# Kernel optimization log

Measured on AMD Instinct MI355X. Metric: run time of the kernel, lower is better.

The kernel has to match this reference:

```python
import math
import jax
import jax.numpy as jnp
from jax import lax
import numpy as np

D_MODEL = 1024
BATCH = 8
SEQ = 4096
DEPTH = 2

GRID_W = 64
CTX_LEN = 256
RMS_EPS = 1e-6
ROPE_THETA = 10000.0
Q_BLOCK = 128

POOL_WINDOWS = (2, 4, 8, 16)
POOL_GROUPS = 4
POOL_WIDTH = 512
POOL_GROUP_DIM = POOL_WIDTH // POOL_GROUPS

DIFF_HEADS = 4
DIFF_QK_DIM = 64
DIFF_V_DIM = 2 * DIFF_QK_DIM
DIFF_QK_WIDTH = 2 * DIFF_HEADS * DIFF_QK_DIM
DIFF_WIDTH = DIFF_HEADS * DIFF_V_DIM

MLA_HEADS = 4
MLA_Q_RANK = 512
MLA_KV_RANK = 256
MLA_NOPE_DIM = 128
MLA_ROPE_DIM = 64
MLA_V_DIM = 128
MLA_WIDTH = MLA_HEADS * MLA_V_DIM

HG_HEADS = 4
HG_K_DIM = 128
HG_V_DIM = 128
HG_QK_WIDTH = HG_HEADS * HG_K_DIM
HG_WIDTH = HG_HEADS * HG_V_DIM
HG_CHUNK = 64

D_FF = 2816
CONV_WIDTH = 3

MIX_WIDTH = POOL_WIDTH + DIFF_WIDTH
EVEN_IN = POOL_WIDTH + 2 * DIFF_QK_WIDTH + DIFF_WIDTH
ODD_IN = MLA_Q_RANK + MLA_KV_RANK + MLA_ROPE_DIM + 3 * HG_QK_WIDTH + 2 * HG_WIDTH
N_EVEN = (DEPTH + 1) // 2
N_ODD = DEPTH // 2


def _rmsnorm(x, g):
    xf = x.astype(jnp.float32)
    y = xf * lax.rsqrt(jnp.mean(xf * xf, axis=-1, keepdims=True) + RMS_EPS)
    return (y * g.astype(jnp.float32)).astype(x.dtype)


def _modulation(cond, w, b):
    m = jax.nn.silu(cond) @ w + b
    m = m.reshape(m.shape[:-1] + (6, 1, D_MODEL))
    return jnp.moveaxis(m, -3, 0)


def _modulate(h, shift, scale):
    return h * (1 + scale) + shift


def _axial_rope_tables(n_tokens, rot_dim, dtype):
    rows = n_tokens // GRID_W
    pos_row = jnp.repeat(jnp.arange(rows), GRID_W)
    pos_col = jnp.tile(jnp.arange(GRID_W), rows)
    axis_dim = rot_dim // 2
    inv_freq = ROPE_THETA ** (-jnp.arange(0, axis_dim, 2, dtype=jnp.float32) / axis_dim)
    ang = jnp.stack([pos_row, pos_col], axis=-1).astype(jnp.float32)[..., None] * inv_freq
    return jnp.cos(ang).astype(dtype), jnp.sin(ang).astype(dtype)


def _apply_axial_rope(x, cos, sin):
    r = x.shape[-1]
    xr = x.reshape(x.shape[:-1] + (2, 2, r // 4))
    bshape = (1, cos.shape[0]) + (1,) * (x.ndim - 3) + (2, r // 4)
    cs = cos.reshape(bshape)
    sn = sin.reshape(bshape)
    x1 = xr[..., 0, :]
    x2 = xr[..., 1, :]
    out = jnp.stack([x1 * cs - x2 * sn, x2 * cs + x1 * sn], axis=-2)
    return out.reshape(x.shape)


def _query_blocks(a):
    b, n = a.shape[:2]
    return jnp.moveaxis(a.reshape((b, n // Q_BLOCK, Q_BLOCK) + a.shape[2:]), 1, 0)


def _merge_blocks(o):
    o = jnp.moveaxis(o, 0, 1)
    return o.reshape((o.shape[0], o.shape[1] * o.shape[2]) + o.shape[3:])


def _multiscale_pool(u):
    b, n, _ = u.shape
    ug = u.reshape(b, n, POOL_GROUPS, POOL_GROUP_DIM).astype(jnp.float32)
    csum = jnp.concatenate([jnp.zeros((b, 1, POOL_GROUPS, POOL_GROUP_DIM), jnp.float32),
                            jnp.cumsum(ug, axis=1)], axis=1)
    half = jnp.array(POOL_WINDOWS, jnp.int32) // 2
    t = jnp.arange(n, dtype=jnp.int32)[:, None]
    lo = jnp.clip(t - half, 0, n)
    hi = jnp.clip(t + half, 0, n)
    grp = jnp.arange(POOL_GROUPS, dtype=jnp.int32)[None, :]
    win_sum = csum[:, hi, grp] - csum[:, lo, grp]
    mean = win_sum / (hi - lo).astype(jnp.float32)[None, :, :, None]
    return (mean - ug).astype(u.dtype)


def _diff_attention(q, k, v, lam):
    scale = DIFF_QK_DIM ** -0.5

    def one(qblk):
        bsz = qblk.shape[0]
        s = jnp.einsum('bqhd,bkhd->bhqk', qblk, k).astype(jnp.float32) * scale
        p = jax.nn.softmax(s, axis=-1).reshape(bsz, DIFF_HEADS, 2, Q_BLOCK, -1)
        a = p[:, :, 0] - lam * p[:, :, 1]
        return jnp.einsum('bhqk,bkhe->bqhe', a.astype(v.dtype), v)

    return _merge_blocks(lax.map(one, _query_blocks(q)))


def _mla_attention(q_nope, q_rope, k_nope, k_rope, v):
    scale = (MLA_NOPE_DIM + MLA_ROPE_DIM) ** -0.5

    def one(blk):
        qn, qr = blk
        s = jnp.einsum('bqhd,bkhd->bhqk', qn, k_nope) + jnp.einsum('bqhr,bkr->bhqk', qr, k_rope)
        p = jax.nn.softmax(s.astype(jnp.float32) * scale, axis=-1)
        return jnp.einsum('bhqk,bkhv->bqhv', p.astype(v.dtype), v)

    return _merge_blocks(lax.map(one, (_query_blocks(q_nope), _query_blocks(q_rope))))


def _hgrn_scan(q, k, v, log_f, s0):
    b, n = q.shape[:2]
    n_chunks = n // HG_CHUNK

    def chunks(a):
        return jnp.moveaxis(a.reshape((b, n_chunks, HG_CHUNK) + a.shape[2:]), 1, 0)

    tri = jnp.tril(jnp.ones((HG_CHUNK, HG_CHUNK), bool))[None, :, :, None, None]

    def step(s, inp):
        qc, kc, vc, gc = inp
        cum = jnp.cumsum(gc, axis=1)
        o_inter = jnp.einsum('bthk,bhkv->bthv', qc * jnp.exp(cum), s)
        rel = jnp.where(tri, cum[:, :, None] - cum[:, None, :], -jnp.inf)
        scores = jnp.einsum('bthk,bshk,btshk->bhts', qc, kc, jnp.exp(rel))
        o_intra = jnp.einsum('bhts,bshv->bthv', scores, vc)
        last = cum[:, -1]
        s_new = jnp.exp(last)[..., None] * s + jnp.einsum(
            'bshk,bshv->bhkv', kc * jnp.exp(last[:, None] - cum), vc)
        return s_new, o_inter + o_intra

    s_fin, o = lax.scan(step, s0, (chunks(q), chunks(k), chunks(v), chunks(log_f)))
    return _merge_blocks(o), s_fin


def _hgrn_direction(q_c, q_l, i_c, i_l, fr_c, fr_l, lb, reverse):
    def gates(fr):
        f = lb + (1.0 - lb) * jax.nn.sigmoid(fr)
        return 1.0 - f, jnp.log(f)

    def orient(a):
        return jnp.flip(a, axis=1) if reverse else a

    k_c, lf_c = gates(fr_c)
    k_l, lf_l = gates(fr_l)
    s0 = jnp.zeros((q_l.shape[0], HG_HEADS, HG_K_DIM, HG_V_DIM), jnp.float32)
    o_c, s_c = _hgrn_scan(orient(q_c), orient(k_c), orient(i_c), orient(lf_c), s0)
    o_l, _ = _hgrn_scan(orient(q_l), orient(k_l), orient(i_l), orient(lf_l), s_c)
    return orient(o_c), orient(o_l)


def _even_mixer(h_c, h_l, w_in, pool_w, pool_scale, lam_vec, subln, w_out, lam_init, cos, sin, need_ctx):
    lam_vec = lam_vec.astype(jnp.float32)
    lam = (jnp.exp(jnp.sum(lam_vec[0] * lam_vec[1])) - jnp.exp(jnp.sum(lam_vec[2] * lam_vec[3]))
           + lam_init)
    split_at = [POOL_WIDTH, POOL_WIDTH + DIFF_QK_WIDTH, POOL_WIDTH + 2 * DIFF_QK_WIDTH]

    def project(h):
        b, n = h.shape[:2]
        u, q, k, v = jnp.split(h @ w_in, split_at, axis=-1)
        return (u, q.reshape(b, n, 2 * DIFF_HEADS, DIFF_QK_DIM), k.reshape(b, n, 2 * DIFF_HEADS, DIFF_QK_DIM),
                v.reshape(b, n, DIFF_HEADS, DIFF_V_DIM))

    def pool_branch(u):
        b, n = u.shape[:2]
        d = _multiscale_pool(u).reshape(b, n, POOL_GROUPS, POOL_GROUP_DIM)
        y = jnp.einsum('blgc,gcd->blgd', d, pool_w).reshape(b, n, POOL_WIDTH)
        return y * pool_scale

    def diff_branch(q, k, v):
        b, n = q.shape[:2]
        o = _diff_attention(q, k, v, lam)
        return (_rmsnorm(o, subln) * (1.0 - lam_init)).reshape(b, n, DIFF_WIDTH)

    u_c, q_c, k_c, v_c = project(h_c)
    u_l, q_l, k_l, v_l = project(h_l)
    q_l = _apply_axial_rope(q_l, cos, sin)
    k_l = _apply_axial_rope(k_l, cos, sin)
    k_all = jnp.concatenate([k_c, k_l], axis=1)
    v_all = jnp.concatenate([v_c, v_l], axis=1)
    y_l = jnp.concatenate([pool_branch(u_l), diff_branch(q_l, k_all, v_all)], axis=-1) @ w_out
    y_c = None
    if need_ctx:
        y_c = jnp.concatenate([pool_branch(u_c), diff_branch(q_c, k_c, v_c)], axis=-1) @ w_out
    return y_c, y_l


def _odd_mixer(h_c, h_l, w_in, q_norm, w_uq, kv_norm, w_ukv, hg_norm, lbs, w_out, cos, sin, need_ctx):
    split_at = np.cumsum([MLA_Q_RANK, MLA_KV_RANK, MLA_ROPE_DIM, HG_QK_WIDTH, HG_QK_WIDTH,
                          HG_QK_WIDTH, HG_WIDTH]).tolist()

    def project(h):
        b, n = h.shape[:2]
        cq, ckv, kr, hq, hf_fwd, hf_bwd, hi, hg = jnp.split(h @ w_in, split_at, axis=-1)
        q = (_rmsnorm(cq, q_norm) @ w_uq).reshape(b, n, MLA_HEADS, MLA_NOPE_DIM + MLA_ROPE_DIM)
        kv = (_rmsnorm(ckv, kv_norm) @ w_ukv).reshape(b, n, MLA_HEADS, MLA_NOPE_DIM + MLA_V_DIM)
        ks = (b, n, HG_HEADS, HG_K_DIM)
        vs = (b, n, HG_HEADS, HG_V_DIM)
        hgrn = (jax.nn.silu(hq).reshape(ks).astype(jnp.float32), hf_fwd.reshape(ks).astype(jnp.float32),
                hf_bwd.reshape(ks).astype(jnp.float32), hi.reshape(vs).astype(jnp.float32), hg.reshape(vs))
        return (q[..., :MLA_NOPE_DIM], q[..., MLA_NOPE_DIM:], kv[..., :MLA_NOPE_DIM],
                kv[..., MLA_NOPE_DIM:], kr, hgrn)

    qn_c, qr_c, kn_c, v_c, kr_c, hg_c = project(h_c)
    qn_l, qr_l, kn_l, v_l, kr_l, hg_l = project(h_l)
    qr_l = _apply_axial_rope(qr_l, cos, sin)
    kr_l = _apply_axial_rope(kr_l, cos, sin)
    mla_l = _mla_attention(qn_l, qr_l, jnp.concatenate([kn_c, kn_l], axis=1),
                           jnp.concatenate([kr_c, kr_l], axis=1), jnp.concatenate([v_c, v_l], axis=1))

    oc_f, ol_f = _hgrn_direction(hg_c[0], hg_l[0], hg_c[3], hg_l[3], hg_c[1], hg_l[1],
                                 lbs[0].reshape(HG_HEADS, HG_K_DIM), False)
    oc_b, ol_b = _hgrn_direction(hg_c[0], hg_l[0], hg_c[3], hg_l[3], hg_c[2], hg_l[2],
                                 lbs[1].reshape(HG_HEADS, HG_K_DIM), True)

    def hgrn_readout(o, gate):
        b, n = gate.shape[:2]
        return (_rmsnorm(o.astype(gate.dtype), hg_norm) * jax.nn.silu(gate)).reshape(b, n, HG_WIDTH)

    def merge(mla, hg_out):
        b, n = mla.shape[:2]
        return jnp.concatenate([mla.reshape(b, n, MLA_WIDTH), hg_out], axis=-1) @ w_out

    y_l = merge(mla_l, hgrn_readout(ol_f + ol_b, hg_l[4]))
    y_c = None
    if need_ctx:
# ... rest of the reference not shown
```

## Files before the change

kernel.hip:

```cpp
#include <hip/hip_runtime.h>
#include <hip/hip_fp16.h>
#include <hip/hip_cooperative_groups.h>
#include <cstdio>
#include <cstdint>
namespace cg = cooperative_groups;

#define DI __device__ __forceinline__
typedef unsigned short u16;
typedef __attribute__((ext_vector_type(8))) short bf16x8;
typedef __attribute__((ext_vector_type(16))) float f32x16;
typedef __attribute__((ext_vector_type(4))) unsigned u32x4;
typedef __attribute__((ext_vector_type(2))) unsigned u32x2;

constexpr int D = 1024, NB = 8, SEQ = 4096, CTX = 256, LT = 4352, M = NB * LT, DFF = 2816;
constexpr float EPS = 1e-6f;
constexpr float LOG2E = 1.4426950408889634f;
constexpr float QS_DIFF = 0.125f * LOG2E;
constexpr float QS_MLA = 0.07216878364870323f * LOG2E;
constexpr int NTHR = 256;

constexpr size_t SZ_WT_OUT = 2ull * 1024 * 1024 * 2;
constexpr size_t SZ_WT_F1 = 5632ull * 1024 * 2;
constexpr size_t SZ_WT_F2 = 1024ull * 2816 * 2;
constexpr size_t SZ_WT_EV = 2048ull * 1024 * 2;
// ... 230 lines not shown
struct RowInfo { int b, pos, mi; bool lat; };
DI RowInfo row_info(int r) {
  RowInfo ri;
  ri.b = r / LT; ri.pos = r - ri.b * LT; ri.lat = ri.pos >= CTX; ri.mi = ri.lat ? ri.b : 8;
  return ri;
}
DI size_t resid_off(const RowInfo& ri) {
  return ri.lat ? ((size_t)ri.b * SEQ + (ri.pos - CTX)) * 1024 : ((size_t)ri.b * CTX + ri.pos) * 1024;
}

DI void norm_mod_row(const float* __restrict__ x, const float* __restrict__ g, const float* __restrict__ sh,
                     const float* __restrict__ sc, u16* __restrict__ hrow, int lane) {
  float4 v[4];
  float ss = 0.f;
#pragma unroll
  for (int i = 0; i < 4; ++i) {
    v[i] = *(const float4*)(x + i * 256 + lane * 4);
    ss += v[i].x * v[i].x + v[i].y * v[i].y + v[i].z * v[i].z + v[i].w * v[i].w;
  }
  ss = wave_sum(ss);
  const float rstd = rsqrtf(ss * (1.f / 1024.f) + EPS);
#pragma unroll
  for (int i = 0; i < 4; ++i) {
    int c = i * 256 + lane * 4;
    float4 gg = *(const float4*)(g + c), s1 = *(const float4*)(sh + c), s2 = *(const float4*)(sc + c);
    u32x2 o;
    o[0] = pk2(v[i].x * rstd * gg.x * (1.f + s2.x) + s1.x, v[i].y * rstd * gg.y * (1.f + s2.y) + s1.y);
    o[1] = pk2(v[i].z * rstd * gg.z * (1.f + s2.z) + s1.z, v[i].w * rstd * gg.w * (1.f + s2.w) + s1.w);
    *(u32x2*)(hrow + c) = o;
  }
}

template <bool NEXT>
DI void resid_row(const u16* __restrict__ y, const float* xs, float* xd, const float* __restrict__ gate,
                  const float* __restrict__ ny, const float* __restrict__ nx, const float* __restrict__ sh,
                  const float* __restrict__ sc, u16* __restrict__ hrow, int lane) {
  float4 v[4];
  float ss = 0.f;
#pragma unroll
  for (int i = 0; i < 4; ++i) {
    u32x2 yy = *(const u32x2*)(y + i * 256 + lane * 4);
    v[i].x = bflo(yy[0]); v[i].y = bfhi(yy[0]); v[i].z = bflo(yy[1]); v[i].w = bfhi(yy[1]);
    ss += v[i].x * v[i].x + v[i].y * v[i].y + v[i].z * v[i].z + v[i].w * v[i].w;
  }
  ss = wave_sum(ss);
  const float rstd = rsqrtf(ss * (1.f / 1024.f) + EPS);
  float ss2 = 0.f;
#pragma unroll
  for (int i = 0; i < 4; ++i) {
    int c = i * 256 + lane * 4;
    float4 xv = *(const float4*)(xs + c), gt = *(const float4*)(gate + c), nn = *(const float4*)(ny + c);
    float4 o;
    o.x = xv.x + gt.x * (v[i].x * rstd * nn.x); o.y = xv.y + gt.y * (v[i].y * rstd * nn.y);
    o.z = xv.z + gt.z * (v[i].z * rstd * nn.z); o.w = xv.w + gt.w * (v[i].w * rstd * nn.w);
    *(float4*)(xd + c) = o;
    v[i] = o;
    ss2 += o.x * o.x + o.y * o.y + o.z * o.z + o.w * o.w;
  }
  if (NEXT) {
    ss2 = wave_sum(ss2);
    const float rstd2 = rsqrtf(ss2 * (1.f / 1024.f) + EPS);
#pragma unroll
    for (int i = 0; i < 4; ++i) {
      int c = i * 256 + lane * 4;
      float4 gg = *(const float4*)(nx + c), s1 = *(const float4*)(sh + c), s2 = *(const float4*)(sc + c);
      u32x2 o;
      o[0] = pk2(v[i].x * rstd2 * gg.x * (1.f + s2.x) + s1.x, v[i].y * rstd2 * gg.y * (1.f + s2.y) + s1.y);
      o[1] = pk2(v[i].z * rstd2 * gg.z * (1.f + s2.z) + s1.z, v[i].w * rstd2 * gg.w * (1.f + s2.w) + s1.w);
      *(u32x2*)(hrow + c) = o;
    }
  }
}

enum { EPI_F32 = 0, EPI_IN0, EPI_IN1, EPI_FFN1, EPI_UQ, EPI_UKV, EPI_POOL };

struct EpiArgs {
  float* outf;
  int layer;
  int seg_lo, seg_hi;
  int aux;
};

DI void mma_ktile(const u16* As, const u16* Bs, f32x16 (&acc)[2][2], int wm, int wn, int r, int h) {
#pragma unroll
  for (int ks = 0; ks < 4; ++ks) {
    bf16x8 a[2], b[2];
#pragma unroll
    for (int i = 0; i < 2; ++i) a[i] = *(const bf16x8*)(As + (wm * 64 + i * 32 + r) * LDT + ks * 16 + h * 8);
#pragma unroll
    for (int j = 0; j < 2; ++j) b[j] = *(const bf16x8*)(Bs + (wn * 64 + j * 32 + r) * LDT + ks * 16 + h * 8);
#pragma unroll
    for (int i = 0; i < 2; ++i)
#pragma unroll
      for (int j = 0; j < 2; ++j) acc[i][j] = MFMA32(a[i], b[j], acc[i][j]);
  }
}

DI void acc_to_lds(float* Ct, f32x16 (&acc)[2][2], int wm, int wn, int r, int h) {
#pragma unroll
  for (int i = 0; i < 2; ++i)
#pragma unroll
    for (int j = 0; j < 2; ++j)
#pragma unroll
      for (int g = 0; g < 16; ++g)
        Ct[(wm * 64 + i * 32 + crow(g, h)) * CLD + wn * 64 + j * 32 + r] = acc[i][j][g];
}

DI void rope8(float* v, const float* Ct_row, int cc8, int d, int n, const Bufs& B) {
  const int axis = d >> 5, pa = axis ? (n & 63) : (n >> 6), f0 = d & 15;
  const bool first = (d & 16) == 0;
  const int pc = first ? cc8 + 16 : cc8 - 16;
  const float4 c0 = *(const float4*)(B.ropec_() + pa * 16 + f0), c1 = *(const float4*)(B.ropec_() + pa * 16 + f0 + 4);
  const float4 s0 = *(const float4*)(B.ropes_() + pa * 16 + f0), s1 = *(const float4*)(B.ropes_() + pa * 16 + f0 + 4);
  const float4 x0 = *(const float4*)(Ct_row + pc), x1 = *(const float4*)(Ct_row + pc + 4);
  const float cs[8] = {c0.x, c0.y, c0.z, c0.w, c1.x, c1.y, c1.z, c1.w};
  const float sn[8] = {s0.x, s0.y, s0.z, s0.w, s1.x, s1.y, s1.z, s1.w};
  const float xp[8] = {x0.x, x0.y, x0.z, x0.w, x1.x, x1.y, x1.z, x1.w};
#pragma unroll
  for (int e = 0; e < 8; ++e) v[e] = first ? v[e] * cs[e] - xp[e] * sn[e] : v[e] * cs[e] + xp[e] * sn[e];
}

DI void ld8(float* v, const float* src) {
  const float4 a = *(const float4*)src, b = *(const float4*)(src + 4);
  v[0] = a.x; v[1] = a.y; v[2] = a.z; v[3] = a.w; v[4] = b.x; v[5] = b.y; v[6] = b.z; v[7] = b.w;
}

template <int EPI>
DI void epilogue(const Params& p, const Bufs& B, const float* Ct, const float* rowss, int rowbase, int n0,
                 const EpiArgs& ea) {
  const int tid = otid();
  if (EPI == EPI_F32) {
#pragma unroll 1
    for (int it = 0; it < 8; ++it) {
      int id = it * 256 + tid, i = id >> 4, cc = id & 15;
      float v[8];
      ld8(v, Ct + i * CLD + cc * 8);
      *(u32x4*)((u16*)ea.outf + (size_t)(rowbase + i) * 1024 + n0 + cc * 8) = pack8(v);
    }
  } else if (EPI == EPI_POOL) {
#pragma unroll 1
    for (int it = 0; it < 8; ++it) {
      int id = it * 256 + tid, i = id >> 4, cc = id & 15;
      float v[8];
#pragma unroll
      for (int e = 0; e < 8; ++e) v[e] = Ct[i * CLD + cc * 8 + e] * p.in[15][ea.aux * 128 + cc * 8 + e];
      *(u32x4*)(B.MIX0_() + (size_t)(rowbase + i) * 1024 + ea.aux * 128 + cc * 8) = pack8(v);
    }
  } else if (EPI == EPI_IN0) {
    const int seg = n0 >> 9, b = rowbase / LT, pos0 = rowbase - b * LT;
    if (seg == 3) {
#pragma unroll 1
      for (int it = 0; it < 8; ++it) {
        int id = it * 256 + tid, c = id & 127, rc = id >> 7;
        float v[8];
#pragma unroll
        for (int e = 0; e < 8; ++e) v[e] = Ct[(rc * 8 + e) * CLD + c];
        int hc = n0 - 1536 + c, vh = hc >> 7, dv = hc & 127;
        *(u32x4*)(B.VT0_() + ((size_t)(b * 4 + vh) * 128 + dv) * LT + pos0 + rc * 8) = pack8(v);
      }
    } else {
#pragma unroll 1
      for (int it = 0; it < 8; ++it) {
        int id = it * 256 + tid, i = id >> 4, cc = id & 15;
        float v[8];
        ld8(v, Ct + i * CLD + cc * 8);
        if (seg == 0) {
          *(u32x4*)(B.U_() + (size_t)(rowbase + i) * 512 + n0 + cc * 8) = pack8(v);
        } else {
          int hc = n0 - 512 * seg + cc * 8, head = hc >> 6, d = hc & 63, pos = pos0 + i;
          if (pos >= CTX) rope8(v, Ct + i * CLD, cc * 8, d, pos - CTX, B);
          if (seg == 1) {
#pragma unroll
            for (int e = 0; e < 8; ++e) v[e] *= QS_DIFF;
          }
          u16* dst = (seg == 1 ? B.Q0_() : B.K0_()) + ((size_t)(b * 8 + head) * LT + pos) * 64 + d;
          *(u32x4*)dst = pack8(v);
        }
      }
// ... 159 lines not shown
      }                                                                                \
    }                                                                                  \
    __syncthreads();                                                                   \
    if ((TNEXT) < nk) {                                                                \
      _Pragma("unroll") for (int it = 0; it < 4; ++it) {                               \
        RA[it] = *(const u32x4*)(A + aoff[it] + (TNEXT) * 64);                         \
        RB[it] = *(const u32x4*)(Bt + boff[it] + (TNEXT) * 64);                        \
      }                                                                                \
    }                                                                                  \
    mma_ktile(Aw, Bw, acc, wm, wn, r, h);                                              \
  }
  for (int t = 0; t < nk; t += 2) {
    GEMM_STEP(ra0, rb0, 0, t + 2)
    GEMM_STEP(ra1, rb1, 1, t + 3)
  }
#undef GEMM_STEP
  __syncthreads();
  acc_to_lds(Ct, acc, wm, wn, r, h);
  if (SUMSQ) {
#pragma unroll
    for (int it = 0; it < 4; ++it) {
      float s = ssq[it];
      s += __shfl_xor(s, 1); s += __shfl_xor(s, 2); s += __shfl_xor(s, 4);
      if (lkc == 0) rowss[it * 32 + lrow] = s;
    }
  }
  __syncthreads();
  epilogue<EPI>(p, B, Ct, rowss, rowbase, n0, ea);
  __syncthreads();
}

DI void pool_tile(char* smem, const Params& p, const Bufs& B, int rt, int g) {
  u16* As = (u16*)smem;
  u16* Bs = As + 2 * 128 * LDT;
  float* Ct = (float*)smem;
  const int tid = otid(), lane = tid & 63, wid = tid >> 6, wm = wid >> 1, wn = wid & 1, r = lane & 31,
            h = lane >> 5;
  const int rowbase = rt * 128;
  const int b = rowbase / LT, pos0 = rowbase - b * LT;
  const int seg_lo = (pos0 < CTX) ? b * LT : b * LT + CTX;
  const int seg_hi = (pos0 < CTX) ? b * LT + CTX : (b + 1) * LT;
#pragma unroll
  for (int it = 0; it < 8; ++it) {
    int c = it * 256 + tid, n = c >> 4, kc = c & 15;
    u32x4 v = *(const u32x4*)(B.wt_pool_() + (size_t)g * 128 * 128 + n * 128 + kc * 8);
    *(u32x4*)(Bs + (kc >> 3) * 128 * LDT + n * LDT + (kc & 7) * 8) = v;
  }
  {
    const int ch = tid & 127, rh = tid >> 7, hw = 1 << g;
    const u16* Ucol = B.U_() + g * 128 + ch;
    const int t0 = rowbase + rh * 64;
    int lo = max(t0 - hw, seg_lo), hi = min(t0 + hw, seg_hi);
    float sum = 0.f;
    for (int s = lo; s < hi; ++s) sum += bf2f(Ucol[(size_t)s * 512]);
    u16* Ad = As + (ch >> 6) * 128 * LDT + (ch & 63);
    for (int i = 0; i < 64; ++i) {
      int t = t0 + i;
      float cnt = (float)(hi - lo);
      float d = sum / cnt - bf2f(Ucol[(size_t)t * 512]);
      Ad[(rh * 64 + i) * LDT] = f2bf(d);
      if (t + hw < seg_hi) { sum += bf2f(Ucol[(size_t)(t + hw) * 512]); hi = t + hw + 1; }
      if (t - hw >= seg_lo) { sum -= bf2f(Ucol[(size_t)(t - hw) * 512]); lo = t - hw + 1; }
    }
  }
  __syncthreads();
  f32x16 acc[2][2];
#pragma unroll
  for (int i = 0; i < 2; ++i)
#pragma unroll
    for (int j = 0; j < 2; ++j)
#pragma unroll
      for (int q = 0; q < 16; ++q) acc[i][j][q] = 0.f;
  mma_ktile(As, Bs, acc, wm, wn, r, h);
  mma_ktile(As + 128 * LDT, Bs + 128 * LDT, acc, wm, wn, r, h);
  __syncthreads();
  acc_to_lds(Ct, acc, wm, wn, r, h);
  __syncthreads();
  EpiArgs ea{}; ea.aux = g;
  epilogue<EPI_POOL>(p, B, Ct, nullptr, rowbase, 0, ea);
  __syncthreads();
}

template <int DQK, int KT>
DI void attn_pass(char* smem, const u16* __restrict__ Qg, const u16* __restrict__ Kg, const u16* __restrict__ VTg,
                  int nk, f32x16 (&O)[4], float& l_out) {
  constexpr int KLD = DQK + 8, NKS = DQK / 16, KCH = DQK / 8, KPT = KT * KCH / 256, VLD = KT + 8, VPT = KT / 16,
                KB = KT / 32, VCH = KT / 8;
  u16* Ks = (u16*)smem;
  u16* Vs = Ks + KT * KLD;
  const int tid = otid(), lane = tid & 63, wid = tid >> 6, r = lane & 31, h = lane >> 5;
  bf16x8 qf[NKS];
#pragma unroll
  for (int ks = 0; ks < NKS; ++ks) qf[ks] = *(const bf16x8*)(Qg + (size_t)(wid * 32 + r) * DQK + ks * 16 + h * 8);
  u32x4 rk[KPT], rv[VPT];
#pragma unroll
  for (int dvb = 0; dvb < 4; ++dvb)
#pragma unroll
    for (int g = 0; g < 16; ++g) O[dvb][g] = 0.f;
  float m = -1e30f, l = 0.f;
  const int nt = nk / KT;
  int kgo[KPT], klo[KPT], vgo[VPT], vlo[VPT];
#pragma unroll
  for (int it = 0; it < KPT; ++it) {
    int c = it * 256 + tid, key = c / KCH, kc = c - key * KCH;
    int rho = (key & ~12) | ((key & 4) << 1) | ((key & 8) >> 1);
    kgo[it] = key * DQK + kc * 8;
    klo[it] = rho * KLD + kc * 8;
  }
#pragma unroll
  for (int it = 0; it < VPT; ++it) {
    int c = it * 256 + tid, dv = c / VCH, kc = c - dv * VCH;
    vgo[it] = dv * LT + kc * 8;
    vlo[it] = dv * VLD + kc * 8;
  }
#pragma unroll
  for (int it = 0; it < KPT; ++it) rk[it] = *(const u32x4*)(Kg + kgo[it]);
#pragma unroll
  for (int it = 0; it < VPT; ++it) rv[it] = *(const u32x4*)(VTg + vgo[it]);
  for (int t = 0; t < nt; ++t) {
    __syncthreads();
#pragma unroll
    for (int it = 0; it < KPT; ++it) *(u32x4*)(Ks + klo[it]) = rk[it];
#pragma unroll
    for (int it = 0; it < VPT; ++it) *(u32x4*)(Vs + vlo[it]) = rv[it];
    __syncthreads();
    if (t + 1 < nt) {
      const u16* Kn = Kg + (size_t)(t + 1) * KT * DQK;
      const u16* Vn = VTg + (t + 1) * KT;
#pragma unroll
      for (int it = 0; it < KPT; ++it) rk[it] = *(const u32x4*)(Kn + kgo[it]);
#pragma unroll
      for (int it = 0; it < VPT; ++it) rv[it] = *(const u32x4*)(Vn + vgo[it]);
    }
    f32x16 S[KB];
#pragma unroll
    for (int kb = 0; kb < KB; ++kb) {
#pragma unroll
      for (int g = 0; g < 16; ++g) S[kb][g] = 0.f;
#pragma unroll
      for (int ks = 0; ks < NKS; ++ks) {
        bf16x8 a = *(const bf16x8*)(Ks + (kb * 32 + r) * KLD + ks * 16 + h * 8);
        S[kb] = MFMA32(a, qf[ks], S[kb]);
      }
    }
    float mx = -1e30f;
#pragma unroll
    for (int kb = 0; kb < KB; ++kb)
#pragma unroll
      for (int g = 0; g < 16; ++g) mx = fmaxf(mx, S[kb][g]);
    mx = fmaxf(mx, __shfl_xor(mx, 32));
    const float mn = fmaxf(m, mx);
    const float alpha = __builtin_amdgcn_exp2f(m - mn);
    const bool chg = __any(mn > m);
    m = mn;
    float ps = 0.f;
#pragma unroll
    for (int kb = 0; kb < KB; ++kb)
#pragma unroll
      for (int g = 0; g < 16; ++g) {
        float pv = __builtin_amdgcn_exp2f(S[kb][g] - mn);
        S[kb][g] = pv;
        ps += pv;
      }
    l = l * alpha + ps;
    if (chg) {
#pragma unroll
      for (int dvb = 0; dvb < 4; ++dvb)
#pragma unroll
        for (int g = 0; g < 16; ++g) O[dvb][g] *= alpha;
    }
    bf16x8 pf[KB][2];
#pragma unroll
    for (int kb = 0; kb < KB; ++kb)
#pragma unroll
      for (int s = 0; s < 2; ++s) {
        u32x4 o;
#pragma unroll
        for (int q = 0; q < 4; ++q) o[q] = pk2(S[kb][8 * s + 2 * q], S[kb][8 * s + 2 * q + 1]);
        pf[kb][s] = __builtin_bit_cast(bf16x8, o);
      }
#pragma unroll
    for (int dvb = 0; dvb < 4; ++dvb) {
#pragma unroll
      for (int kb = 0; kb < KB; ++kb)
#pragma unroll
        for (int s = 0; s < 2; ++s) {
          bf16x8 a = *(const bf16x8*)(Vs + (dvb * 32 + r) * VLD + kb * 32 + s * 16 + h * 8);
          O[dvb] = MFMA32(a, pf[kb][s], O[dvb]);
        }
      if (dvb & 1) asm volatile("" ::: "memory");
    }
  }
  l_out = l + __shfl_xor(l, 32);
}

DI void diff_attn_item(char* smem, const Params& p, const Bufs& B, int b, int vh, int pos0, int nk) {
  const int tid = otid(), lane = tid & 63, wid = tid >> 6, r = lane & 31, h = lane >> 5;
  f32x16 O[4];
  unsigned* Okl = (unsigned*)(smem + 40960);
  const float lam = B.lam_()[0];
  const u16* VT = B.VT0_() + (size_t)(b * 4 + vh) * 128 * LT;
  float ss = 0.f;
#pragma unroll
  for (int e = 0; e < 2; ++e) {
    const int head = 2 * vh + e;
    const u16* Q = B.Q0_() + ((size_t)(b * 8 + head) * LT + pos0) * 64;
    const u16* K = B.K0_() + (size_t)(b * 8 + head) * LT * 64;
    float l;
    attn_pass<64, 64>(smem, Q, K, VT, nk, O, l);
    const float inv = 1.f / l;
    if (e == 0) {
#pragma unroll
      for (int dvb = 0; dvb < 4; ++dvb)
#pragma unroll
        for (int q = 0; q < 8; ++q) Okl[(dvb * 8 + q) * 256 + tid] = pk2(O[dvb][2 * q] * inv, O[dvb][2 * q + 1] * inv);
    } else {
#pragma unroll
      for (int dvb = 0; dvb < 4; ++dvb)
#pragma unroll
        for (int q = 0; q < 8; ++q) {
          unsigned o0 = Okl[(dvb * 8 + q) * 256 + tid];
          float a0 = bflo(o0) - lam * (O[dvb][2 * q] * inv), a1 = bfhi(o0) - lam * (O[dvb][2 * q + 1] * inv);
          O[dvb][2 * q] = a0; O[dvb][2 * q + 1] = a1;
          ss += a0 * a0 + a1 * a1;
        }
    }
  }
  ss += __shfl_xor(ss, 32);
  const float rstd = rsqrtf(ss * (1.f / 128.f) + EPS) * 0.8f;
  const float* sub = p.in[17];
  u16* orow = B.MIX0_() + (size_t)(b * LT + pos0 + wid * 32 + r) * 1024 + 512 + vh * 128;
#pragma unroll
  for (int dvb = 0; dvb < 4; ++dvb)
#pragma unroll
    for (int g = 0; g < 4; ++g) {
      int dv0 = dvb * 32 + 8 * g + 4 * h;
      u32x2 o;
      o[0] = pk2(O[dvb][4 * g] * rstd * sub[dv0], O[dvb][4 * g + 1] * rstd * sub[dv0 + 1]);
      o[1] = pk2(O[dvb][4 * g + 2] * rstd * sub[dv0 + 2], O[dvb][4 * g + 3] * rstd * sub[dv0 + 3]);
      *(u32x2*)(orow + dv0) = o;
    }
}

DI void mla_attn_item(char* smem, const Bufs& B, int b, int hd, int qt) {
  const int lane = otid() & 63, wid = otid() >> 6, r = lane & 31, h = lane >> 5;
  f32x16 O[4];
  float l;
  const u16* Q = B.QF_() + ((size_t)(b * 4 + hd) * SEQ + qt * 128) * 192;
  const u16* K = B.KF_() + (size_t)(b * 4 + hd) * LT * 192;
  const u16* VT = B.VT1_() + (size_t)(b * 4 + hd) * 128 * LT;
  attn_pass<192, 32>(smem, Q, K, VT, LT, O, l);
  const float inv = 1.f / l;
  u16* orow = B.MIX1_() + (size_t)(b * LT + CTX + qt * 128 + wid * 32 + r) * 1024 + hd * 128;
#pragma unroll
  for (int dvb = 0; dvb < 4; ++dvb)
#pragma unroll
    for (int g = 0; g < 4; ++g) {
      int dv0 = dvb * 32 + 8 * g + 4 * h;
      u32x2 o;
      o[0] = pk2(O[dvb][4 * g] * inv, O[dvb][4 * g + 1] * inv);
      o[1] = pk2(O[dvb][4 * g + 2] * inv, O[dvb][4 * g + 3] * inv);
      *(u32x2*)(orow + dv0) = o;
    }
}

constexpr int HLD = 136;
DI void hgrn_item(char* smem, const Bufs& B, int b, int hd, int dir) {
  u16* Qs = (u16*)smem;
  u16* Ksm = Qs + 64 * HLD;
  u16* KsT = Ksm + 64 * HLD;
  u16* VsT = KsT + 128 * LDT;
  float* emid = (float*)(VsT + 128 * LDT);
  float* ecm = emid + 128;
  const int tid = otid(), lane = tid & 63, w = tid >> 6, r = lane & 31, h = lane >> 5;
  f32x16 S[4];
#pragma unroll
  for (int kb = 0; kb < 4; ++kb)
#pragma unroll
    for (int g = 0; g < 16; ++g) S[kb][g] = 0.f;
  const u16* LFd = B.LF_() + (size_t)dir * M * 512;
  u16* OHd = B.OH_() + (size_t)dir * M * 512;
  for (int ci = 0; ci < 68; ++ci) {
    const int c = dir ? (ci < 4 ? 3 - ci : 71 - ci) : ci;
    const int rowc = b * LT + c * 64;
#pragma unroll
    for (int it = 0; it < 4; ++it) {
      int cid = it * 256 + tid, pp = cid >> 4, cc = cid & 15;
      size_t grow = (size_t)(rowc + (dir ? 63 - pp : pp));
      u32x4 qv = *(const u32x4*)(B.HQ_() + grow * 512 + hd * 128 + cc * 8);
      u32x4 lv = *(const u32x4*)(LFd + grow * 512 + hd * 128 + cc * 8);
      u32x4 vv = *(const u32x4*)(B.HI_() + grow * 512 + hd * 128 + cc * 8);
      *(u32x4*)(Qs + pp * HLD + cc * 8) = qv;
      *(u32x4*)(Ksm + pp * HLD + cc * 8) = lv;
#pragma unroll
      for (int q = 0; q < 4; ++q) {
        VsT[(cc * 8 + 2 * q) * LDT + pp] = (u16)(vv[q] & 0xffffu);
        VsT[(cc * 8 + 2 * q + 1) * LDT + pp] = (u16)(vv[q] >> 16);
      }
    }
    __syncthreads();
    {
      const int ch = tid & 127, half = tid >> 7;
      float tot0 = 0.f;
      for (int pp = 0; pp < 32; ++pp) tot0 += h2f(Ksm[pp * HLD + ch]);
      __syncthreads();
      float run = half ? 0.f : -tot0;
#pragma unroll
      for (int p8 = 0; p8 < 4; ++p8) {
        float kt[8];
#pragma unroll
        for (int e = 0; e < 8; ++e) {
          int pp = half * 32 + p8 * 8 + e;
          float lf = h2f(Ksm[pp * HLD + ch]);
          run += lf;
          float q = bf2f(Qs[pp * HLD + ch]);
          float er = __expf(run);
          Qs[pp * HLD + ch] = f2bf(q * er);
          kt[e] = (1.f - __expf(lf)) / er;
          Ksm[pp * HLD + ch] = f2bf(kt[e]);
        }
        *(u32x4*)(KsT + ch * LDT + half * 32 + p8 * 8) = pack8(kt);
      }
      if (half == 0) emid[ch] = __expf(tot0); else ecm[ch] = __expf(run);
    }
    __syncthreads();
    bf16x8 xa[4][2];
#pragma unroll
    for (int kb = 0; kb < 4; ++kb) {
#pragma unroll
      for (int g = 0; g < 16; ++g) S[kb][g] *= emid[kb * 32 + crow(g, h)];
#pragma unroll
      for (int s = 0; s < 2; ++s) {
        u32x4 o;
#pragma unroll
        for (int q = 0; q < 4; ++q) o[q] = pk2(S[kb][8 * s + 2 * q], S[kb][8 * s + 2 * q + 1]);
        xa[kb][s] = __builtin_bit_cast(bf16x8, o);
      }
    }
#pragma unroll
    for (int tb = 0; tb < 2; ++tb) {
      f32x16 oT;
#pragma unroll
      for (int g = 0; g < 16; ++g) oT[g] = 0.f;
#pragma unroll
      for (int kb = 0; kb < 4; ++kb)
#pragma unroll
        for (int s = 0; s < 2; ++s) {
          const u16* qp = Qs + (tb * 32 + r) * HLD + kb * 32 + s * 16 + 4 * h;
          u32x2 lo = *(const u32x2*)qp, hi = *(const u32x2*)(qp + 8);
          u32x4 bq = {lo[0], lo[1], hi[0], hi[1]};
          oT = MFMA32(xa[kb][s], __builtin_bit_cast(bf16x8, bq), oT);
        }
#pragma unroll
      for (int sb = 0; sb <= tb; ++sb) {
        f32x16 P;
#pragma unroll
        for (int g = 0; g < 16; ++g) P[g] = 0.f;
#pragma unroll
        for (int ks = 0; ks < 8; ++ks) {
          bf16x8 a = *(const bf16x8*)(Ksm + (sb * 32 + r) * HLD + ks * 16 + h * 8);
          bf16x8 bb = *(const bf16x8*)(Qs + (tb * 32 + r) * HLD + ks * 16 + h * 8);
          P = MFMA32(a, bb, P);
        }
        if (sb == tb) {
#pragma unroll
          for (int g = 0; g < 16; ++g) P[g] = (crow(g, h) <= r) ? P[g] : 0.f;
        }
#pragma unroll
        for (int s = 0; s < 2; ++s) {
          u32x4 o;
#pragma unroll
          for (int q = 0; q < 4; ++q) o[q] = pk2(P[8 * s + 2 * q], P[8 * s + 2 * q + 1]);
          const u16* vp = VsT + (w * 32 + r) * LDT + sb * 32 + s * 16 + 4 * h;
          u32x2 lo = *(const u32x2*)vp, hi = *(const u32x2*)(vp + 8);
          u32x4 av = {lo[0], lo[1], hi[0], hi[1]};
          oT = MFMA32(__builtin_bit_cast(bf16x8, av), __builtin_bit_cast(bf16x8, o), oT);
// ... 100 lines not shown
      const int n_lat = 8 * 4 * 32, n_ctx = 8 * 4 * 2, n_pool = 272 * 4;
      for (int it = bid; it < n_lat; it += nb) {
        int b = it >> 7, vh = (it >> 5) & 3, qt = it & 31;
        diff_attn_item(smem, p, B, b, vh, CTX + qt * 128, LT);
      }
      for (int it = nb - 1 - bid; it < n_ctx; it += nb) {
        int b = it >> 3, vh = (it >> 1) & 3, qt = it & 1;
        diff_attn_item(smem, p, B, b, vh, qt * 128, CTX);
      }
      for (int it = nb - 1 - bid; it < n_pool; it += nb) pool_tile(smem, p, B, it >> 2, it & 3);
    } break;
    case 4: {
      EpiArgs ea{}; ea.outf = B.Y0_();
      TileIter ti(272, 8);
      for (int rt, nt; ti.next(rt, nt);) {
        gemm_tile<EPI_F32, false>(smem, p, B, B.MIX0_(), 1024, rt * 128, 0, M, B.wt_out_(), 1024, nt * 128, ea);
      }
    } break;
    case 5: case 8: {
      const bool first = (ph == 5);
      const u16* Yb = (const u16*)B.Y0_();
      for (int it = bid; it < M / 32; it += nb) {
        for (int rr = 0; rr < 8; ++rr) {
          int row = it * 32 + rr * 4 + wid;
          RowInfo ri = row_info(row);
          size_t ro = resid_off(ri);
          const float* md0 = B.mod_() + (size_t)(0 * 9 + ri.mi) * 6144;
          const float* md1 = B.mod_() + (size_t)(1 * 9 + ri.mi) * 6144;
          float* xd = (ri.lat ? p.out : B.xc_()) + ro;
          if (first) {
            const float* xs = (ri.lat ? p.in[0] : p.in[2]) + ro;
            resid_row<true>(Yb + (size_t)row * 1024, xs, xd, md0 + 2 * 1024, p.in[6] + 1 * 1024, p.in[6] + 2 * 1024,
                            md0 + 3 * 1024, md0 + 4 * 1024, B.H_() + (size_t)row * 1024, lane);
          } else {
            resid_row<true>(Yb + (size_t)row * 1024, xd, xd, md0 + 5 * 1024, p.in[6] + 3 * 1024,
                            p.in[6] + 4 * 1024 + 0, md1, md1 + 1024, B.H_() + (size_t)row * 1024, lane);
          }
        }
      }
    } break;
    case 6: {
      const int n = 288 * 44;
      TileIter ti(288, 44);
      for (int rtile, nt; ti.next(rtile, nt);) {
        int b = rtile / 36, jj = rtile - b * 36;
        EpiArgs ea{}; ea.layer = 0;
        int j;
        if (jj < 3) { ea.seg_lo = b * LT; ea.seg_hi = b * LT + CTX; j = jj; }
        else { ea.seg_lo = b * LT + CTX; ea.seg_hi = (b + 1) * LT; j = jj - 3; }
        gemm_tile<EPI_FFN1, false>(smem, p, B, B.H_(), 1024, ea.seg_lo + 126 * j - 1, ea.seg_lo, ea.seg_hi, B.wt_f1_(), 1024,
                                   nt * 128, ea);
      }
    } break;
    case 7: {
      EpiArgs ea{}; ea.outf = B.Y0_();
      TileIter ti(272, 8);
      for (int rt, nt; ti.next(rt, nt);) {
        gemm_tile<EPI_F32, false>(smem, p, B, B.G0_(), DFF, rt * 128, 0, M, B.wt_f2_(), DFF, nt * 128, ea);
      }
    } break;
    case 9: {
      const int n = 272 * 27;
      EpiArgs ea{};
      TileIter ti(272, 27);
      for (int rt, nt; ti.next(rt, nt);) {
        gemm_tile<EPI_IN1, false>(smem, p, B, B.H_(), 1024, rt * 128, 0, M, B.wt_od_(), 1024, nt * 128, ea);
      }
    } break;
    case 10: {
      const int n_q = 256 * 6, n_kv = 272 * 8;
      EpiArgs ea{};
      TileIter tq(256, 6);
      for (int rt, nt; tq.next(rt, nt);) {
        gemm_tile<EPI_UQ, true>(smem, p, B, B.CQ_(), 512, lat_rowbase(rt), 0, M, B.wt_uq_(), 512, nt * 128, ea);
      }
      TileIter tk(272, 8);
      for (int rt, nt; tk.next(rt, nt);) {
        gemm_tile<EPI_UKV, true>(smem, p, B, B.CKV_(), 256, rt * 128, 0, M, B.wt_ukv_(), 256, nt * 128, ea);
      }
      for (int it = nb - 1 - bid; it < NW_FFN; it += nb) ffn_weight_item(smem, p, B, 1, it);
    } break;
    case 11: {
      const int n_h = 64, n_a = 8 * 4 * 32;
      for (int it = bid; it < n_h; it += nb) hgrn_item(smem, B, it >> 3, (it >> 1) & 3, it & 1);
      for (int it = nb - 1 - bid; it < n_a; it += nb) mla_attn_item(smem, B, it >> 7, (it >> 5) & 3, it & 31);
    } break;
    case 12: {
      const int n = NB * SEQ * 4 / 4;
      for (int it = bid; it < n; it += nb) {
        int j = it * 4 + wid, rl = j >> 2, hd = j & 3;
        int grow = (rl >> 12) * LT + CTX + (rl & 4095);
        hgrn_readout_row(p, B, grow, hd, lane);
      }
    } break;
    case 13: {
      EpiArgs ea{}; ea.outf = B.Y1_();
      TileIter ti(256, 8);
      for (int rt, nt; ti.next(rt, nt);) {
        gemm_tile<EPI_F32, false>(smem, p, B, B.MIX1_(), 1024, lat_rowbase(rt), 0, M, B.wt_out_() + 1024 * 1024, 1024,
                                  nt * 128, ea);
      }
    } break;
    case 14: case 17: {
      const bool first = (ph == 14);
      for (int it = bid; it < NB * SEQ / 32; it += nb) {
        for (int rr = 0; rr < 8; ++rr) {
          int rl = it * 32 + rr * 4 + wid;
          int bb = rl >> 12, row = bb * LT + CTX + (rl & 4095);
          float* xd = p.out + (size_t)rl * 1024;
          const float* md1 = B.mod_() + (size_t)(1 * 9 + bb) * 6144;
          const float* ng = p.in[6] + 4 * 1024;
          if (first)
            resid_row<true>((const u16*)B.Y1_() + (size_t)row * 1024, xd, xd, md1 + 2 * 1024, ng + 1 * 1024, ng + 2 * 1024,
                            md1 + 3 * 1024, md1 + 4 * 1024, B.H_() + (size_t)row * 1024, lane);
          else
            resid_row<false>((const u16*)B.Y1_() + (size_t)row * 1024, xd, xd, md1 + 5 * 1024, ng + 3 * 1024, nullptr, nullptr, nullptr,
                             nullptr, lane);
        }
      }
    } break;
    case 15: {
      const int n = 264 * 44;
      TileIter ti(264, 44);
      for (int rtile, nt; ti.next(rtile, nt);) {
        int b = rtile / 33, j = rtile - b * 33;
        EpiArgs ea{}; ea.layer = 1; ea.seg_lo = b * LT + CTX; ea.seg_hi = (b + 1) * LT;
        gemm_tile<EPI_FFN1, false>(smem, p, B, B.H_(), 1024, ea.seg_lo + 126 * j - 1, ea.seg_lo, ea.seg_hi, B.wt_f1_(), 1024,
                                   nt * 128, ea);
      }
    } break;
    case 16: {
      EpiArgs ea{}; ea.outf = B.Y1_();
      TileIter ti(256, 8);
      for (int rt, nt; ti.next(rt, nt);) {
        gemm_tile<EPI_F32, false>(smem, p, B, B.G1_(), DFF, lat_rowbase(rt), 0, M, B.wt_f2_(), DFF, nt * 128, ea);
      }
    } break;
    default: break;
  }
}

#define XB_TMO      128
#define XB_XCNT(j)  (256  + 64 * (j))
#define XB_XSUB(j)  (1280 + 64 * (j))
#define XB_XGEN(j)  (2304 + 64 * (j))
#define XB_TOP      3328
#define XB_TOPGEN   3392
#define XCD_BAR_WORDS 3456
#define XB_SPIN_CAP (1u << 18)
#define LAS __attribute__((address_space(3)))
DI unsigned xb_ld(unsigned* p) { return __hip_atomic_load(p, __ATOMIC_RELAXED, __HIP_MEMORY_SCOPE_AGENT); }
DI unsigned xb_add(unsigned* p, unsigned v) { return __hip_atomic_fetch_add(p, v, __ATOMIC_RELAXED, __HIP_MEMORY_SCOPE_AGENT); }
DI unsigned xb_xcc_id() { return (unsigned)__builtin_amdgcn_s_getreg((3 << 11) | 20) & 0xFu; }
#define XB_SPIN(cond, bar) do { unsigned _sp = 0; while (cond) { __builtin_amdgcn_s_sleep(1); \
    if ((++_sp & 255u) == 0u) { if (xb_ld(&(bar)[XB_TMO])) break; if (_sp > XB_SPIN_CAP) { atomicAdd(&(bar)[XB_TMO], 1u); break; } } } } while (0)
struct XcdBarrier { unsigned* bar; unsigned x; volatile LAS unsigned* st; };
DI XcdBarrier xcd_barrier_post(unsigned* bar, volatile LAS unsigned* st) {
  XcdBarrier b; b.bar = bar; b.x = xb_xcc_id(); b.st = st;
  if (threadIdx.x == 0) (void)xb_add(&bar[XB_XCNT(b.x)], 1u);
  return b;
}
DI void xcd_barrier_complete(unsigned* bar, unsigned x, unsigned& nloc, unsigned& nx) {
  const unsigned G = gridDim.x * gridDim.y * gridDim.z;
  unsigned sum, cnt, mine, sp = 0u;
  for (;;) {
    sum = 0u; cnt = 0u; mine = 0u;
#pragma unroll
    for (unsigned j = 0; j < 16; ++j) { const unsigned c = xb_ld(&bar[XB_XCNT(j)]); sum += c; cnt += (c > 0u) ? 1u : 0u; mine = (j == x) ? c : mine; }
    if (sum == G) break;
    __builtin_amdgcn_s_sleep(1);
    if ((++sp & 255u) == 0u) { if (xb_ld(&bar[XB_TMO])) break; if (sp > XB_SPIN_CAP) { atomicAdd(&bar[XB_TMO], 1u); break; } }
  }
  nloc = mine > 0u ? mine : 1u; nx = cnt > 0u ? cnt : 1u;
}
DI void xcd_barrier(const XcdBarrier& b) {
  asm volatile("s_waitcnt vmcnt(0)" ::: "memory");
  __syncthreads();
  if (threadIdx.x == 0) {
    unsigned* bar = b.bar;
    __builtin_amdgcn_s_waitcnt(0);
    unsigned nloc = b.st[0], nx = b.st[1];
    if (nloc == 0u) { xcd_barrier_complete(bar, b.x, nloc, nx); b.st[0] = nloc; b.st[1] = nx; }
    const unsigned old = xb_add(&bar[XB_XSUB(b.x)], 1u);
    const unsigned gen = old / nloc;
    if (old + 1u == (gen + 1u) * nloc) {
      __builtin_amdgcn_fence(__ATOMIC_RELEASE, "agent");
      asm volatile("s_waitcnt vmcnt(0)" ::: "memory");
      const unsigned og = xb_add(&bar[XB_TOP], 1u);
      const unsigned tg = og / nx;
      if (og + 1u == (tg + 1u) * nx) xb_add(&bar[XB_TOPGEN], 1u);
      else XB_SPIN(xb_ld(&bar[XB_TOPGEN]) == tg, bar);
      __builtin_amdgcn_fence(__ATOMIC_ACQUIRE, "agent");
      xb_add(&bar[XB_XGEN(b.x)], 1u);
      asm volatile("s_waitcnt vmcnt(0)" ::: "memory");
    } else {
      XB_SPIN(xb_ld(&bar[XB_XGEN(b.x)]) == gen, bar);
      __builtin_amdgcn_fence(__ATOMIC_ACQUIRE, "agent");
      asm volatile("s_waitcnt vmcnt(0)" ::: "memory");
    }
  }
  __syncthreads();
}
#define RUNPH(k)                                                                       \
  if (p.ph_lo <= (k) && (k) < p.ph_hi) {                                               \
    run_phase((k), p, B, smem);                                                        \
    if ((k) + 1 < p.ph_hi) {                                                           \
      if ((k) == 0) cg::this_grid().sync();                                            \
      else xcd_barrier(xb);                                                            \
    }                                                                                  \
  }
__global__ void __launch_bounds__(NTHR, 2) fwd_megakernel(Params p) {
  extern __shared__ __attribute__((aligned(16))) char smem[];
  const Bufs B = make_bufs(p.ws);
  volatile LAS unsigned* xst = (volatile LAS unsigned*)(smem + SMEM_MAIN);
  if (threadIdx.x == 0) { xst[0] = 0u; xst[1] = 0u; xst[2] = 0u; xst[3] = 0u; }
  __syncthreads();
  const XcdBarrier xb = xcd_barrier_post((unsigned*)(p.ws + OFF_LAM + 256), xst);
  RUNPH(0) RUNPH(1) RUNPH(2) RUNPH(3) RUNPH(4) RUNPH(5) RUNPH(6) RUNPH(7) RUNPH(8)
  RUNPH(9) RUNPH(10) RUNPH(11) RUNPH(12) RUNPH(13) RUNPH(14) RUNPH(15) RUNPH(16) RUNPH(17)
}

constexpr bool ONE_LAUNCH = true;

extern "C" void kernel_launch(void* const* d_in, const int* in_sizes, int n_in, void* d_out, int out_size, void* d_ws,
                              size_t ws_size, hipStream_t stream) {
  static int grid_blocks = 0;
  if (!grid_blocks) {
    int dev = 0, cus = 0, per_cu = 0;
    hipGetDevice(&dev);
    hipDeviceGetAttribute(&cus, hipDeviceAttributeMultiprocessorCount, dev);
    hipFuncSetAttribute((const void*)fwd_megakernel, hipFuncAttributeMaxDynamicSharedMemorySize, SMEM_BYTES);
    hipOccupancyMaxActiveBlocksPerMultiprocessor(&per_cu, fwd_megakernel, NTHR, SMEM_BYTES);
    if (per_cu < 1) per_cu = 1;
    if (per_cu > 2) per_cu = 2;
    grid_blocks = cus * per_cu;
  }
  if (ws_size < WS_NEEDED) {
    fprintf(stderr, "workspace too small: %zu < %zu\n", ws_size, (size_t)WS_NEEDED);
    return;
  }
  Params p{};
  for (int i = 0; i < 25; ++i) p.in[i] = (const float*)d_in[i];
  p.out = (float*)d_out;
  p.ws = (char*)d_ws;
  if (ONE_LAUNCH) {
    p.ph_lo = 0; p.ph_hi = NPHASE;
    hipMemsetAsync((char*)d_ws + OFF_LAM + 256, 0, XCD_BAR_WORDS * 4, stream);
    void* args[] = {&p};
    hipError_t e = hipLaunchCooperativeKernel((const void*)fwd_megakernel, dim3(grid_blocks), dim3(NTHR), args,
                                              SMEM_BYTES, stream);
    if (e != hipSuccess) fprintf(stderr, "cooperative launch failed: %s (grid %d)\n", hipGetErrorString(e), grid_blocks);
  } else {
    for (int ph = 0; ph < NPHASE; ++ph) {
      p.ph_lo = ph; p.ph_hi = ph + 1;
      hipLaunchKernelGGL(fwd_megakernel, dim3(grid_blocks), dim3(NTHR), SMEM_BYTES, stream, p);
    }
  }
}
```

Before: 5.485 ms.

## Add double-buffered attention pass, dynamic work queue, MFMA priority, coalesced V loads

Adds a double-buffered attention inner loop (K/V staged in two LDS buffers with register prefetch two tiles ahead) used by MLA attention, while differential attention keeps the single-buffer version. Phase 11 replaces static strided item assignment for HGRN and MLA attention with atomic-counter dynamic scheduling to balance load. MFMA k-tile loops raise wave priority via s_setprio, and the HGRN value transpose load is remapped so lanes walk positions for less LDS bank conflict. Risks include extra LDS use for two stages, atomic overhead per item, and the counter reset memset now running in both launch modes.

```diff
diff --git a/kernel.hip b/kernel.hip
--- a/kernel.hip
+++ b/kernel.hip
@@ -336,6 +336,7 @@
 };
 
 DI void mma_ktile(const u16* As, const u16* Bs, f32x16 (&acc)[2][2], int wm, int wn, int r, int h) {
+  __builtin_amdgcn_s_setprio(1);
 #pragma unroll
   for (int ks = 0; ks < 4; ++ks) {
     bf16x8 a[2], b[2];
@@ -348,6 +349,7 @@
 #pragma unroll
       for (int j = 0; j < 2; ++j) acc[i][j] = MFMA32(a[i], b[j], acc[i][j]);
   }
+  __builtin_amdgcn_s_setprio(0);
 }
 
 DI void acc_to_lds(float* Ct, f32x16 (&acc)[2][2], int wm, int wn, int r, int h) {
@@ -673,7 +675,7 @@
 }
 
 template <int DQK, int KT>
-DI void attn_pass(char* smem, const u16* __restrict__ Qg, const u16* __restrict__ Kg, const u16* __restrict__ VTg,
+DI void attn_pass_sb(char* smem, const u16* __restrict__ Qg, const u16* __restrict__ Kg, const u16* __restrict__ VTg,
                   int nk, f32x16 (&O)[4], float& l_out) {
   constexpr int KLD = DQK + 8, NKS = DQK / 16, KCH = DQK / 8, KPT = KT * KCH / 256, VLD = KT + 8, VPT = KT / 16,
                 KB = KT / 32, VCH = KT / 8;
@@ -785,6 +787,131 @@
   l_out = l + __shfl_xor(l, 32);
 }
 
+template <int DQK, int KT>
+DI void attn_pass(char* smem, const u16* __restrict__ Qg, const u16* __restrict__ Kg, const u16* __restrict__ VTg,
+                  int nk, f32x16 (&O)[4], float& l_out) {
+  constexpr int KLD = DQK + 8, NKS = DQK / 16, KCH = DQK / 8, KPT = KT * KCH / 256, VLD = KT + 8, VPT = KT / 16,
+                KB = KT / 32, VCH = KT / 8, STAGE = KT * KLD + 128 * VLD;
+  u16* base = (u16*)smem;
+  const int tid = otid(), lane = tid & 63, wid = tid >> 6, r = lane & 31, h = lane >> 5;
+  bf16x8 qf[NKS];
+#pragma unroll
+  for (int ks = 0; ks < NKS; ++ks) qf[ks] = *(const bf16x8*)(Qg + (size_t)(wid * 32 + r) * DQK + ks * 16 + h * 8);
+  u32x4 rk[KPT], rv[VPT];
+#pragma unroll
+  for (int dvb = 0; dvb < 4; ++dvb)
+#pragma unroll
+    for (int g = 0; g < 16; ++g) O[dvb][g] = 0.f;
+  float m = -1e30f, l = 0.f;
+  const int nt = nk / KT;
+#define KGO(it, T) ({ int c_ = (it) * 256 + (T), key_ = c_ / KCH; key_ * DQK + (c_ - key_ * KCH) * 8; })
+#define KLO(it, T) ({ int c_ = (it) * 256 + (T), key_ = c_ / KCH, kc_ = c_ - key_ * KCH; \
+                      int rho_ = (key_ & ~12) | ((key_ & 4) << 1) | ((key_ & 8) >> 1); rho_ * KLD + kc_ * 8; })
+#define VGO(it, T) ({ int c_ = (it) * 256 + (T), dv_ = c_ / VCH; dv_ * LT + (c_ - dv_ * VCH) * 8; })
+#define VLO(it, T) ({ int c_ = (it) * 256 + (T), dv_ = c_ / VCH; KT * KLD + dv_ * VLD + (c_ - dv_ * VCH) * 8; })
+  { const int tq = otid();
+#pragma unroll
+  for (int it = 0; it < KPT; ++it) rk[it] = *(const u32x4*)(Kg + KGO(it, tq));
+#pragma unroll
+  for (int it = 0; it < VPT; ++it) rv[it] = *(const u32x4*)(VTg + VGO(it, tq));
+  __syncthreads();
+#pragma unroll
+  for (int it = 0; it < KPT; ++it) *(u32x4*)(base + KLO(it, tq)) = rk[it];
+#pragma unroll
+  for (int it = 0; it < VPT; ++it) *(u32x4*)(base + VLO(it, tq)) = rv[it];
+  if (nt > 1) {
+#pragma unroll
+    for (int it = 0; it < KPT; ++it) rk[it] = *(const u32x4*)(Kg + (size_t)KT * DQK + KGO(it, tq));
+#pragma unroll
+    for (int it = 0; it < VPT; ++it) rv[it] = *(const u32x4*)(VTg + KT + VGO(it, tq));
+  }
+  }
+  __syncthreads();
+  for (int t = 0; t < nt; ++t) {
+    const u16* Ks = base + (t & 1) * STAGE;
+    const u16* Vs = Ks + KT * KLD;
+    f32x16 S[KB];
+#pragma unroll
+    for (int kb = 0; kb < KB; ++kb) {
+#pragma unroll
+      for (int g = 0; g < 16; ++g) S[kb][g] = 0.f;
+#pragma unroll
+      for (int ks = 0; ks < NKS; ++ks) {
+        bf16x8 a = *(const bf16x8*)(Ks + (kb * 32 + r) * KLD + ks * 16 + h * 8);
+        S[kb] = MFMA32(a, qf[ks], S[kb]);
+      }
+    }
+    if (t + 1 < nt) {
+      const int tq = otid();
+      u16* nb_ = base + ((t + 1) & 1) * STAGE;
+#pragma unroll
+      for (int it = 0; it < KPT; ++it) *(u32x4*)(nb_ + KLO(it, tq)) = rk[it];
+#pragma unroll
+      for (int it = 0; it < VPT; ++it) *(u32x4*)(nb_ + VLO(it, tq)) = rv[it];
+      if (t + 2 < nt) {
+        const u16* Kn = Kg + (size_t)(t + 2) * KT * DQK;
+        const u16* Vn = VTg + (t + 2) * KT;
+#pragma unroll
+        for (int it = 0; it < KPT; ++it) rk[it] = *(const u32x4*)(Kn + KGO(it, tq));
+#pragma unroll
+        for (int it = 0; it < VPT; ++it) rv[it] = *(const u32x4*)(Vn + VGO(it, tq));
+      }
+    }
+    float mx = -1e30f;
+#pragma unroll
+    for (int kb = 0; kb < KB; ++kb)
+#pragma unroll
+      for (int g = 0; g < 16; ++g) mx = fmaxf(mx, S[kb][g]);
+    mx = fmaxf(mx, __shfl_xor(mx, 32));
+    const float mn = fmaxf(m, mx);
+    const float alpha = __builtin_amdgcn_exp2f(m - mn);
+    const bool chg = __any(mn > m);
+    m = mn;
+    float ps = 0.f;
+#pragma unroll
+    for (int kb = 0; kb < KB; ++kb)
+#pragma unroll
+      for (int g = 0; g < 16; ++g) {
+        float pv = __builtin_amdgcn_exp2f(S[kb][g] - mn);
+        S[kb][g] = pv;
+        ps += pv;
+      }
+    l = l * alpha + ps;
+    if (chg) {
+#pragma unroll
+      for (int dvb = 0; dvb < 4; ++dvb)
+#pragma unroll
+        for (int g = 0; g < 16; ++g) O[dvb][g] *= alpha;
+    }
+    bf16x8 pf[KB][2];
+#pragma unroll
+    for (int kb = 0; kb < KB; ++kb)
+#pragma unroll
+      for (int s = 0; s < 2; ++s) {
+        u32x4 o;
+#pragma unroll
+        for (int q = 0; q < 4; ++q) o[q] = pk2(S[kb][8 * s + 2 * q], S[kb][8 * s + 2 * q + 1]);
+        pf[kb][s] = __builtin_bit_cast(bf16x8, o);
+      }
+#pragma unroll
+    for (int dvb = 0; dvb < 4; ++dvb) {
+#pragma unroll
+      for (int kb = 0; kb < KB; ++kb)
+#pragma unroll
+        for (int s = 0; s < 2; ++s) {
+          bf16x8 a = *(const bf16x8*)(Vs + (dvb * 32 + r) * VLD + kb * 32 + s * 16 + h * 8);
+          O[dvb] = MFMA32(a, pf[kb][s], O[dvb]);
+        }
+    }
+    __syncthreads();
+  }
+  l_out = l + __shfl_xor(l, 32);
+#undef KGO
+#undef KLO
+#undef VGO
+#undef VLO
+}
+
 DI void diff_attn_item(char* smem, const Params& p, const Bufs& B, int b, int vh, int pos0, int nk) {
   const int tid = otid(), lane = tid & 63, wid = tid >> 6, r = lane & 31, h = lane >> 5;
   f32x16 O[4];
@@ -798,7 +925,7 @@
     const u16* Q = B.Q0_() + ((size_t)(b * 8 + head) * LT + pos0) * 64;
     const u16* K = B.K0_() + (size_t)(b * 8 + head) * LT * 64;
     float l;
-    attn_pass<64, 64>(smem, Q, K, VT, nk, O, l);
+    attn_pass_sb<64, 64>(smem, Q, K, VT, nk, O, l);
     const float inv = 1.f / l;
     if (e == 0) {
 #pragma unroll
@@ -880,9 +1007,14 @@
       size_t grow = (size_t)(rowc + (dir ? 63 - pp : pp));
       u32x4 qv = *(const u32x4*)(B.HQ_() + grow * 512 + hd * 128 + cc * 8);
       u32x4 lv = *(const u32x4*)(LFd + grow * 512 + hd * 128 + cc * 8);
-      u32x4 vv = *(const u32x4*)(B.HI_() + grow * 512 + hd * 128 + cc * 8);
       *(u32x4*)(Qs + pp * HLD + cc * 8) = qv;
       *(u32x4*)(Ksm + pp * HLD + cc * 8) = lv;
+    }
+#pragma unroll
+    for (int it = 0; it < 4; ++it) {
+      const int cc = it * 4 + w, pp = lane;
+      size_t grow = (size_t)(rowc + (dir ? 63 - pp : pp));
+      u32x4 vv = *(const u32x4*)(B.HI_() + grow * 512 + hd * 128 + cc * 8);
 #pragma unroll
       for (int q = 0; q < 4; ++q) {
         VsT[(cc * 8 + 2 * q) * LDT + pp] = (u16)(vv[q] & 0xffffu);
@@ -1149,8 +1281,24 @@
     } break;
     case 11: {
       const int n_h = 64, n_a = 8 * 4 * 32;
-      for (int it = bid; it < n_h; it += nb) hgrn_item(smem, B, it >> 3, (it >> 1) & 3, it & 1);
-      for (int it = nb - 1 - bid; it < n_a; it += nb) mla_attn_item(smem, B, it >> 7, (it >> 5) & 3, it & 31);
+      unsigned* qctr = (unsigned*)(p.ws + OFF_LAM + 256) + 64;
+      volatile int* sitem = (volatile int*)(smem + SMEM_MAIN + 8);
+      for (;;) {
+        __syncthreads();
+        if (otid() == 0) *sitem = (int)atomicAdd(qctr, 1u);
+        __syncthreads();
+        const int it = *sitem;
+        if (it >= n_h) break;
+        hgrn_item(smem, B, it >> 3, (it >> 1) & 3, it & 1);
+      }
+      for (;;) {
+        __syncthreads();
+        if (otid() == 0) *sitem = (int)atomicAdd(qctr + 1, 1u);
+        __syncthreads();
+        const int it = *sitem;
+        if (it >= n_a) break;
+        mla_attn_item(smem, B, it >> 7, (it >> 5) & 3, it & 31);
+      }
     } break;
     case 12: {
       const int n = NB * SEQ * 4 / 4;
@@ -1310,9 +1458,10 @@
   for (int i = 0; i < 25; ++i) p.in[i] = (const float*)d_in[i];
   p.out = (float*)d_out;
   p.ws = (char*)d_ws;
+  hipMemsetAsync((char*)d_ws + OFF_LAM + 256, 0, XCD_BAR_WORDS * 4, stream);
   if (ONE_LAUNCH) {
     p.ph_lo = 0; p.ph_hi = NPHASE;
-    hipMemsetAsync((char*)d_ws + OFF_LAM + 256, 0, XCD_BAR_WORDS * 4, stream);
+
     void* args[] = {&p};
     hipError_t e = hipLaunchCooperativeKernel((const void*)fwd_megakernel, dim3(grid_blocks), dim3(NTHR), args,
                                               SMEM_BYTES, stream);
```

Measured after the change: 5.356 ms. 2.4% less time.
